# Performance work log

Measured on AMD Instinct MI355X. Metric: run time of the kernel, lower is better.

Reference implementation:

```python
import jax, jax.numpy as jnp
from jax import lax

D_MODEL = 1024
BATCH = 32
SEQ = 256
DEPTH = 2
DEC_BATCH = 8
DEC_SEQ = 1024
PAST_LEN = 256

GRID_W = 64
Q_BLOCK = 128
CHUNK = 128
HEAD_DIM = 64
ATTN_W = D_MODEL // 2
N_HEADS = ATTN_W // HEAD_DIM
N_KV_HEADS = N_HEADS // 4
KV_W = N_KV_HEADS * HEAD_DIM
LRU_W = D_MODEL // 4
LRU_BLOCKS = 4
LRU_BW = LRU_W // LRU_BLOCKS
CONV_W = 4
RG_C = 8.0
MLP_W = D_MODEL // 4
MLP_GROUPS = 4
MLP_GW = MLP_W // MLP_GROUPS
MIX_W = ATTN_W + LRU_W + MLP_W
IN_W = ATTN_W + 2 * KV_W + 2 * LRU_W + 2 * MLP_W
SPLITS = (ATTN_W, ATTN_W + KV_W, ATTN_W + 2 * KV_W,
          ATTN_W + 2 * KV_W + LRU_W, ATTN_W + 2 * KV_W + 2 * LRU_W)
D_FF = 4 * D_MODEL
ROPE_THETA = 10000.0
ALPHA = (2 * DEPTH) ** 0.25
BETA = (8 * DEPTH) ** -0.25
EPS = 1e-6


def _layernorm(x, g, b):
    xf = x.astype(jnp.float32)
    mu = jnp.mean(xf, -1, keepdims=True)
    var = jnp.mean(jnp.square(xf - mu), -1, keepdims=True)
    return ((xf - mu) * lax.rsqrt(var + EPS) * g + b).astype(x.dtype)


def _rmsnorm(x, g):
    xf = x.astype(jnp.float32)
    return (xf * lax.rsqrt(jnp.mean(xf * xf, -1, keepdims=True) + EPS) * g).astype(x.dtype)


def _axial_rope(x):
    L = x.shape[1]
    rows = L // GRID_W
    pos_row = jnp.repeat(jnp.arange(rows), GRID_W).astype(jnp.float32)
    pos_col = jnp.tile(jnp.arange(GRID_W), rows).astype(jnp.float32)
    n_f = HEAD_DIM // 4
    inv = ROPE_THETA ** (-jnp.arange(n_f, dtype=jnp.float32) / n_f)
    ang = jnp.concatenate([pos_row[:, None] * inv, pos_col[:, None] * inv], -1)
    cos = jnp.cos(ang)[None, :, None, :]
    sin = jnp.sin(ang)[None, :, None, :]
    x1 = x[..., 0::2].astype(jnp.float32)
    x2 = x[..., 1::2].astype(jnp.float32)
    o = jnp.stack([x1 * cos - x2 * sin, x1 * sin + x2 * cos], -1)
    return o.reshape(x.shape).astype(x.dtype)


def _block_attention(q, k, v):
    B, Lq = q.shape[:2]
    G = N_HEADS // N_KV_HEADS
    nb = Lq // Q_BLOCK
    qb = q.reshape(B, nb, Q_BLOCK, N_KV_HEADS, G, HEAD_DIM).transpose(1, 0, 2, 3, 4, 5)
    scale = HEAD_DIM ** -0.5

    def one_block(qblk):
        s = jnp.einsum('bqkgd,btkd->bkgqt', qblk, k).astype(jnp.float32) * scale
        p = jax.nn.softmax(s, axis=-1).astype(v.dtype)
        return jnp.einsum('bkgqt,btkd->bqkgd', p, v)

    o = lax.map(one_block, qb)
    return o.transpose(1, 0, 2, 3, 4, 5).reshape(B, Lq, ATTN_W)


def _dwconv(x, w, b):
    L = x.shape[1]
    left = (CONV_W - 1) // 2
    right = CONV_W - 1 - left
    xp = jnp.pad(x, ((0, 0), (left, right), (0, 0)))
    return sum(xp[:, j:j + L] * w[j] for j in range(CONV_W)) + b


def _rglru_dir(x, wa, ba, wx, bx, lam, h0):
    B, L, _ = x.shape
    xb = x.reshape(B, L, LRU_BLOCKS, LRU_BW)
    r = jax.nn.sigmoid((jnp.einsum('blnc,ncd->blnd', xb, wa).reshape(B, L, LRU_W) + ba).astype(jnp.float32))
    i = jax.nn.sigmoid((jnp.einsum('blnc,ncd->blnd', xb, wx).reshape(B, L, LRU_W) + bx).astype(jnp.float32))
    log_a = -RG_C * jax.nn.softplus(-lam.astype(jnp.float32)) * r
    a = jnp.exp(log_a)
    u = jnp.sqrt(-jnp.expm1(2.0 * log_a)) * i * x.astype(jnp.float32)

    def combine(e1, e2):
        a1, b1 = e1
        a2, b2 = e2
        return a1 * a2, a2 * b1 + b2

    A, Bc = lax.associative_scan(combine, (a, u), axis=1)
    h = A * h0.astype(jnp.float32)[:, None, :] + Bc
    return h, h[:, -1]


def _rglru_bidir(x, lp, h0):
    hf, sf = _rglru_dir(x, lp['wa'][0], lp['ba'][0], lp['wx'][0], lp['bx'][0], lp['lam'][0], h0[:, 0])
    hb, sb = _rglru_dir(jnp.flip(x, 1), lp['wa'][1], lp['ba'][1], lp['wx'][1], lp['bx'][1],
                        lp['lam'][1], h0[:, 1])
    y = (hf + jnp.flip(hb, 1)).astype(x.dtype)
    return y, jnp.stack([sf, sb], 1).astype(x.dtype)


def _chunk_gmlp(zm, lp):
    z = jax.nn.gelu(zm)
    u, v = z[..., :MLP_W], z[..., MLP_W:]
    v = _layernorm(v, lp['mlp_g'], lp['mlp_b'])
    B, L, _ = v.shape
    vb = v.reshape(B, L // CHUNK, CHUNK, MLP_GROUPS, MLP_GW)
    s = jnp.einsum('gpq,bnqgc->bnpgc', lp['ws'], vb) + lp['bs'].T[None, None, :, :, None]
    return u * s.reshape(B, L, MLP_W)


def _mixer(h, lp, ctx):
    B, L, _ = h.shape
    z = h @ lp['w_in']
    q, k, v, xr, gr, zm = jnp.split(z, SPLITS, axis=-1)
    q = _rmsnorm(q.reshape(B, L, N_HEADS, HEAD_DIM), lp['q_g'])
    k = _rmsnorm(k.reshape(B, L, N_KV_HEADS, HEAD_DIM), lp['k_g'])
    v = v.reshape(B, L, N_KV_HEADS, HEAD_DIM)
    if ctx is None:
        attn = _block_attention(q, k, v)
        h0 = jnp.zeros((B, 2, LRU_W), h.dtype)
    else:
        ck, cv, cs = ctx
        keys = jnp.concatenate([ck, _axial_rope(k)], axis=1)
        vals = jnp.concatenate([cv, v], axis=1)
        attn = _block_attention(_axial_rope(q), keys, vals)
        h0 = cs
    xc = _dwconv(xr, lp['conv_w'], lp['conv_b'])
    y_lru, s_fin = _rglru_bidir(xc, lp, h0)
    y_lru = y_lru * jax.nn.gelu(gr)
    y_mlp = _chunk_gmlp(zm, lp)
    out = jnp.concatenate([attn, y_lru, y_mlp], axis=-1) @ lp['w_out']
    return out, k, v, s_fin


def _layer(x, mod, lp, ctx):
    sh1, sc1, g1, sh2, sc2, g2 = jnp.split(mod, 6, axis=-1)
    out, k, v, s = _mixer(x * (1 + sc1) + sh1, lp, ctx)
    x = _layernorm(ALPHA * x + g1 * out, lp['ln1_g'], lp['ln1_b'])
    hff = x * (1 + sc2) + sh2
    f = jnp.square(jax.nn.relu(hff @ lp['w_ff1'] + lp['b_ff1'])) @ lp['w_ff2'] + lp['b_ff2']
    x = _layernorm(ALPHA * x + g2 * f, lp['ln2_g'], lp['ln2_b'])
    return x, k, v, s


def setup_inputs(seed: int = 0) -> dict:
    key = jax.random.key(seed)
    ks = jax.random.split(key, 40)
    nrm = lambda i, shape, s: jax.random.normal(ks[i], shape, jnp.float32) * s
    a8 = jax.random.uniform(ks[20], (DEPTH, 2, LRU_W), jnp.float32, 0.9, 0.999)
    sig = a8 ** (1.0 / RG_C)
    lam = jnp.log(sig) - jnp.log1p(-sig)
    return {
        "x_prompt": nrm(0, (BATCH, SEQ, D_MODEL), 1.0),
        "x_sample": nrm(1, (DEC_BATCH, DEC_SEQ, D_MODEL), 1.0),
        "c": nrm(2, (DEC_BATCH, D_MODEL), 1.0),
        "cache_k": nrm(3, (DEC_BATCH, DEPTH, PAST_LEN, N_KV_HEADS, HEAD_DIM), 1.0),
        "cache_v": nrm(4, (DEC_BATCH, DEPTH, PAST_LEN, N_KV_HEADS, HEAD_DIM), 1.0),
        "state_lru": nrm(5, (DEC_BATCH, DEPTH, 2, LRU_W), 0.5),
        "c_ctx": nrm(6, (D_MODEL,), 1.0),
        "w_ada": nrm(7, (DEPTH, D_MODEL, 6 * D_MODEL), 0.5 * D_MODEL ** -0.5),
        "b_ada": nrm(8, (DEPTH, 6 * D_MODEL), 0.02),
        "w_in": nrm(9, (DEPTH, D_MODEL, IN_W), D_MODEL ** -0.5),
        "q_norm_g": 1.0 + nrm(10, (DEPTH, HEAD_DIM), 0.02),
        "k_norm_g": 1.0 + nrm(11, (DEPTH, HEAD_DIM), 0.02),
        "conv_w": nrm(12, (DEPTH, CONV_W, LRU_W), CONV_W ** -0.5),
        "conv_b": nrm(13, (DEPTH, LRU_W), 0.02),
        "lru_wa": nrm(14, (DEPTH, 2, LRU_BLOCKS, LRU_BW, LRU_BW), LRU_BW ** -0.5),
        "lru_ba": nrm(15, (DEPTH, 2, LRU_W), 0.02),
        "lru_wx": nrm(16, (DEPTH, 2, LRU_BLOCKS, LRU_BW, LRU_BW), LRU_BW ** -0.5),
        "lru_bx": nrm(17, (DEPTH, 2, LRU_W), 0.02),
        "lru_lam": lam,
        "mlp_norm_g": 1.0 + nrm(18, (DEPTH, MLP_W), 0.02),
        "mlp_norm_b": nrm(19, (DEPTH, MLP_W), 0.02),
        "mlp_ws": nrm(21, (DEPTH, MLP_GROUPS, CHUNK, CHUNK), 0.5 * CHUNK ** -0.5),
        "mlp_bs": 1.0 + nrm(22, (DEPTH, MLP_GROUPS, CHUNK), 0.02),
        "w_out": nrm(23, (DEPTH, MIX_W, D_MODEL), BETA * MIX_W ** -0.5),
        "ln1_g": 1.0 + nrm(24, (DEPTH, D_MODEL), 0.02),
        "ln1_b": nrm(25, (DEPTH, D_MODEL), 0.02),
        "w_ff1": nrm(26, (DEPTH, D_MODEL, D_FF), D_MODEL ** -0.5),
        "b_ff1": nrm(27, (DEPTH, D_FF), 0.02),
        "w_ff2": nrm(28, (DEPTH, D_FF, D_MODEL), BETA * D_FF ** -0.5),
        "b_ff2": nrm(29, (DEPTH, D_MODEL), 0.02),
        "ln2_g": 1.0 + nrm(30, (DEPTH, D_MODEL), 0.02),
        "ln2_b": nrm(31, (DEPTH, D_MODEL), 0.02),
    }


def reference(x_prompt, x_sample, c, cache_k, cache_v, state_lru, c_ctx, w_ada, b_ada, w_in,
              q_norm_g, k_norm_g, conv_w, conv_b, lru_wa, lru_ba, lru_wx, lru_bx, lru_lam,
              mlp_norm_g, mlp_norm_b, mlp_ws, mlp_bs, w_out, ln1_g, ln1_b, w_ff1, b_ff1,
              w_ff2, b_ff2, ln2_g, ln2_b):
    y_prompt = x_prompt
    y_sample = x_sample
    new_k, new_v, new_s = [], [], []
    for l in range(DEPTH):
        lp = dict(w_in=w_in[l], q_g=q_norm_g[l], k_g=k_norm_g[l], conv_w=conv_w[l], conv_b=conv_b[l],
                  wa=lru_wa[l], ba=lru_ba[l], wx=lru_wx[l], bx=lru_bx[l], lam=lru_lam[l],
                  mlp_g=mlp_norm_g[l], mlp_b=mlp_norm_b[l], ws=mlp_ws[l], bs=mlp_bs[l],
                  w_out=w_out[l], ln1_g=ln1_g[l], ln1_b=ln1_b[l], w_ff1=w_ff1[l], b_ff1=b_ff1[l],
                  w_ff2=w_ff2[l], b_ff2=b_ff2[l], ln2_g=ln2_g[l], ln2_b=ln2_b[l])
        mod_ctx = (jax.nn.silu(c_ctx) @ w_ada[l] + b_ada[l])[None, None, :]
        mod_lat = (jax.nn.silu(c) @ w_ada[l] + b_ada[l])[:, None, :]
        y_prompt, k_l, v_l, s_l = _layer(y_prompt, mod_ctx, lp, None)
        new_k.append(k_l)
        new_v.append(v_l)
        new_s.append(s_l)
        y_sample, _, _, _ = _layer(y_sample, mod_lat, lp,
                                   (cache_k[:, l], cache_v[:, l], state_lru[:, l]))
    new_cache_k = jnp.stack(new_k, axis=1)
    new_cache_v = jnp.stack(new_v, axis=1)
    new_state_lru = jnp.stack(new_s, axis=1)
    return (y_prompt, y_sample, new_cache_k, new_cache_v, new_state_lru)
```

## Files before the change

### kernel.hip

```cpp
#include <hip/hip_runtime.h>
#include <hip/hip_cooperative_groups.h>
#include <cstdio>
#include <cstdint>
namespace cg = cooperative_groups;

#ifndef MULTI_LAUNCH
#define MULTI_LAUNCH 0
#endif

typedef unsigned short bf16_t;
using bf16x8 = __attribute__((ext_vector_type(8))) short;
using f32x4 = __attribute__((ext_vector_type(4))) float;
#define DEV __device__ __forceinline__
#define VTID ((int)(threadIdx.x & 255))
#define VBID ((int)(blockIdx.x * 2 + (threadIdx.x >> 8)))
#define VNB ((int)(gridDim.x * 2))

constexpr int MT = 16384;
constexpr int NPHASE = 18;
constexpr size_t OFF_YK = 16777216, OFF_YV = OFF_YK + 2097152, OFF_ST = OFF_YV + 2097152;
constexpr float ALPHA = 1.41421356237f;
constexpr float QSCALE = 0.125f * 1.4426950408889634f;
constexpr int SMEM_BYTES = 131072;

struct Params {
  const float *x_prompt, *x_sample, *c, *cache_k, *cache_v, *state_lru, *c_ctx, *w_ada, *b_ada, *w_in,
      *q_g, *k_g, *conv_w, *conv_b, *lru_wa, *lru_ba, *lru_wx, *lru_bx, *lru_lam, *mlp_g, *mlp_b, *mlp_ws, *mlp_bs,
      *w_out, *ln1_g, *ln1_b, *w_ff1, *b_ff1, *w_ff2, *b_ff2, *ln2_g, *ln2_b;
  float* out;
  bf16_t *wt_in, *wt_out, *wt_ff1, *wt_ff2, *wt_lru;
  float *mod, *rope;
  bf16_t *abuf;
  bf16_t *zf;
  float *au;
  bf16_t *kb_lat, *vt_lat;
  bf16_t *kb_ctx, *vt_ctx;
  unsigned *bar;
};

union U8 { uint4 u; bf16x8 v; bf16_t h[8]; unsigned w[4]; };

DEV float bf2f(bf16_t h) { return __uint_as_float(((unsigned)h) << 16); }
DEV bf16_t f2bf(float f) { unsigned u = __float_as_uint(f); u += 0x7fffu + ((u >> 16) & 1u); return (bf16_t)(u >> 16); }
DEV unsigned pack2(float a, float b) { unsigned r; asm volatile("v_cvt_pk_bf16_f32 %0, %1, %2" : "=v"(r) : "v"(a), "v"(b)); return r; }
DEV float gelu_t(float x) { float y = 0.7978845608028654f * (x + 0.044715f * x * x * x); float t = 1.f - 2.f / (1.f + __expf(2.f * y)); return 0.5f * x * (1.f + t); }
DEV float sigmoidf_(float x) { return 1.f / (1.f + __expf(-x)); }
DEV int cond_of(int m) { return m < 8192 ? 0 : 1 + ((m - 8192) >> 10); }
DEV f32x4 mfma16(bf16x8 a, bf16x8 b, f32x4 c) { return __builtin_amdgcn_mfma_f32_16x16x32_bf16(a, b, c, 0, 0, 0); }
DEV float wave_sum(float v) {
#pragma unroll
  for (int o = 32; o >= 1; o >>= 1) v += __shfl_xor(v, o);
  return v;
}

DEV void transpose_tile(const float* __restrict__ src, bf16_t* __restrict__ dst, int lds_, int ldd, char* smem) {
  float* T = (float*)smem;
  const int tid = VTID;
#pragma unroll
  for (int i = 0; i < 4; ++i) {
    int k = (tid >> 4) + 16 * i, n4 = (tid & 15) * 4;
    float4 v = *(const float4*)(src + (size_t)k * lds_ + n4);
    T[k * 65 + n4 + 0] = v.x; T[k * 65 + n4 + 1] = v.y; T[k * 65 + n4 + 2] = v.z; T[k * 65 + n4 + 3] = v.w;
  }
  __syncthreads();
#pragma unroll
  for (int i = 0; i < 2; ++i) {
    int n = (tid >> 3) + 32 * i, k8 = (tid & 7) * 8;
    U8 o;
#pragma unroll
    for (int j = 0; j < 4; ++j) o.w[j] = pack2(T[(k8 + 2 * j) * 65 + n], T[(k8 + 2 * j + 1) * 65 + n]);
    *(uint4*)(dst + (size_t)n * ldd + k8) = o.u;
  }
  __syncthreads();
}
DEV void transpose_w(const float* __restrict__ W, bf16_t* __restrict__ Wt, int K, int N, int tk, int tn, char* smem) {
  transpose_tile(W + (size_t)(tk * 64) * N + tn * 64, Wt + (size_t)(tn * 64) * K + tk * 64, N, K, smem);
}

DEV void phase0(const Params& p, char* smem) {
  const int tid = VTID;
  const int NT0 = 192 + 2 * 2768, NITEMS = NT0 + 128 + 64 + 2;
  for (int it = VBID; it < NITEMS; it += VNB) {
    if (it < 192) {
      const int l = it / 96, n0 = (it % 96) * 64;
      float* s = (float*)smem;
      float* red = s + 9 * 1024;
      for (int idx = tid; idx < 9 * 1024; idx += 256) {
        int c = idx >> 10, k = idx & 1023;
        float v = (c == 0) ? p.c_ctx[k] : p.c[(c - 1) * 1024 + k];
        s[idx] = v / (1.f + __expf(-v));
      }
      __syncthreads();
      const int kq = tid >> 6, n = tid & 63;
      float acc[9];
#pragma unroll
      for (int c = 0; c < 9; ++c) acc[c] = 0.f;
      const float* wp = p.w_ada + ((size_t)l * 1024 + kq * 256) * 6144 + n0 + n;
#pragma unroll 4
      for (int k = 0; k < 256; ++k) {
        float wv = wp[(size_t)k * 6144];
#pragma unroll
        for (int c = 0; c < 9; ++c) acc[c] += s[c * 1024 + kq * 256 + k] * wv;
      }
#pragma unroll
      for (int c = 0; c < 9; ++c) red[(kq * 9 + c) * 64 + n] = acc[c];
      __syncthreads();
      for (int idx = tid; idx < 576; idx += 256) {
        int c = idx >> 6, nn = idx & 63;
        float v = red[(0 * 9 + c) * 64 + nn] + red[(1 * 9 + c) * 64 + nn] + red[(2 * 9 + c) * 64 + nn] + red[(3 * 9 + c) * 64 + nn] +
                  p.b_ada[l * 6144 + n0 + nn];
        p.mod[((size_t)l * 9 + c) * 6144 + n0 + nn] = v;
      }
      __syncthreads();
    } else if (it >= NT0 && it < NT0 + 128) {
      const int j = it - NT0, tt = j & 3, kvh = (j >> 2) & 1, l = (j >> 3) & 1, b = j >> 4;
      transpose_tile(p.cache_v + ((size_t)(b * 2 + l) * 256 + tt * 64) * 128 + kvh * 64, p.vt_lat + ((size_t)((l * 8 + b) * 2 + kvh) * 64) * 1280 + tt * 64, 128, 1280, smem);
    } else if (it >= NT0 + 128 && it < NT0 + 192) {
      const int j = it - NT0 - 128;
#pragma unroll
      for (int i = 0; i < 4; ++i) {
        const int e = (j * 1024 + i * 256 + tid) * 8;
        const int d = e & 63, kvh = (e >> 6) & 1, t = (e >> 7) & 255, l = (e >> 15) & 1, b = e >> 16;
        const float4 a0 = *(const float4*)(p.cache_k + e), a1 = *(const float4*)(p.cache_k + e + 4);
        U8 o; o.w[0] = pack2(a0.x, a0.y); o.w[1] = pack2(a0.z, a0.w); o.w[2] = pack2(a1.x, a1.y); o.w[3] = pack2(a1.z, a1.w);
        *(uint4*)(p.kb_lat + ((size_t)((l * 8 + b) * 2 + kvh) * 1280 + t) * 64 + d) = o.u;
      }
    } else if (it >= NT0 + 192) {
      if (it == NT0 + 192)
      for (int idx = tid; idx < 1024; idx += 256) {
        int pp = idx >> 4, f = idx & 15;
        float inv = powf(10000.f, -(float)f / 16.f);
        float ang = (float)pp * inv;
        float nrev = rintf(ang * 0.15915494309189535f);
        float r = fmaf(-nrev, 6.28125f, ang);
        r = fmaf(-nrev, 0.0019353071795864769f, r);
        p.rope[idx * 2 + 0] = __cosf(r);
        p.rope[idx * 2 + 1] = __sinf(r);
      }
    } else {
      int t = it - 192;
      const int l = t / 2768, r = t % 2768;
      if (r < 448) transpose_w(p.w_in + (size_t)l * 1024 * 1792, p.wt_in + (size_t)l * 1792 * 1024, 1024, 1792, r / 28, r % 28, smem);
      else if (r < 704) { int i = r - 448; transpose_w(p.w_out + (size_t)l * 1024 * 1024, p.wt_out + (size_t)l * 1024 * 1024, 1024, 1024, i / 16, i % 16, smem); }
      else if (r < 1728) { int i = r - 704; transpose_w(p.w_ff1 + (size_t)l * 1024 * 4096, p.wt_ff1 + (size_t)l * 4096 * 1024, 1024, 4096, i / 64, i % 64, smem); }
      else if (r < 2752) { int i = r - 1728; transpose_w(p.w_ff2 + (size_t)l * 4096 * 1024, p.wt_ff2 + (size_t)l * 1024 * 4096, 4096, 1024, i / 16, i % 16, smem); }
      else {
        int idx = r - 2752;
        int dir = idx >> 3, blk = (idx >> 1) & 3, mat = idx & 1;
        const float* src = (mat == 0 ? p.lru_wa : p.lru_wx) + (size_t)(((l * 2 + dir) * 4 + blk)) * 4096;
        bf16_t* dst = p.wt_lru + (size_t)((((l * 2 + dir) * 4 + blk) * 2 + mat)) * 4096;
        transpose_tile(src, dst, 64, 64, smem);
      }
    }
  }
}

DEV void ln_mod_phase(const Params& p, int l, int mode) {
  const int lane = threadIdx.x & 63, w = threadIdx.x >> 6;
  const float* lg = nullptr; const float* lb = nullptr;
  if (mode == 1) { lg = p.ln2_g + (l - 1) * 1024; lb = p.ln2_b + (l - 1) * 1024; }
  else if (mode == 2) { lg = p.ln1_g + l * 1024; lb = p.ln1_b + l * 1024; }
  else if (mode == 3) { lg = p.ln2_g + l * 1024; lb = p.ln2_b + l * 1024; }
  const int shoff = (mode == 2) ? 3072 : 0;
  for (int m = blockIdx.x * 8 + w; m < MT; m += gridDim.x * 8) {
    const float* src;
    if (mode == 0) src = (m < 8192) ? p.x_prompt + (size_t)m * 1024 : p.x_sample + (size_t)(m - 8192) * 1024;
    else src = p.out + (size_t)m * 1024;
    float4 v[4];
#pragma unroll
    for (int i = 0; i < 4; ++i) v[i] = *(const float4*)(src + i * 256 + lane * 4);
    if (mode != 0) {
      float s = 0.f;
#pragma unroll
      for (int i = 0; i < 4; ++i) s += v[i].x + v[i].y + v[i].z + v[i].w;
      const float mean = wave_sum(s) * (1.f / 1024.f);
      float s2 = 0.f;
#pragma unroll
      for (int i = 0; i < 4; ++i) { float a = v[i].x - mean, b = v[i].y - mean, c = v[i].z - mean, d = v[i].w - mean; s2 += a * a + b * b + c * c + d * d; }
      const float rstd = rsqrtf(wave_sum(s2) * (1.f / 1024.f) + 1e-6f);
#pragma unroll
      for (int i = 0; i < 4; ++i) {
        float4 g = *(const float4*)(lg + i * 256 + lane * 4), b = *(const float4*)(lb + i * 256 + lane * 4);
        v[i].x = (v[i].x - mean) * rstd * g.x + b.x; v[i].y = (v[i].y - mean) * rstd * g.y + b.y;
        v[i].z = (v[i].z - mean) * rstd * g.z + b.z; v[i].w = (v[i].w - mean) * rstd * g.w + b.w;
        *(float4*)(p.out + (size_t)m * 1024 + i * 256 + lane * 4) = v[i];
      }
    }
    if (mode != 3) {
      const float* md = p.mod + ((size_t)l * 9 + cond_of(m)) * 6144 + shoff;
#pragma unroll
      for (int i = 0; i < 4; ++i) {
        float4 sh = *(const float4*)(md + i * 256 + lane * 4), sc = *(const float4*)(md + 1024 + i * 256 + lane * 4);
        uint2 o;
        o.x = pack2(v[i].x * (1.f + sc.x) + sh.x, v[i].y * (1.f + sc.y) + sh.y);
        o.y = pack2(v[i].z * (1.f + sc.z) + sh.z, v[i].w * (1.f + sc.w) + sh.w);
        *(uint2*)(p.abuf + (size_t)m * 1024 + i * 256 + lane * 4) = o;
      }
    }
  }
}

#define LAS3 __attribute__((address_space(3)))
namespace g8 {
// ... 124 lines not shown
      for (int b = 0; b < 2; ++b)
#pragma unroll
        for (int m = 0; m < 4; ++m)
#pragma unroll
          for (int n = 0; n < 2; ++n) acc[a][b][m][n] = (f32x4){0.f, 0.f, 0.f, 0.f};
    cpm = npm; cpn = npn; cA = nA; cB = nB; ++ui;
  }
  PG8_WAIT_V(0);
  if (wr == 0) PG8_BAR;
  PG8_BAR;
#undef PG8_SA
#undef PG8_SB
#undef PG8_STAGE
#undef PG8_LDA
#undef PG8_LDB
#undef PG8_MMA
#undef PG8_WAIT_V
#undef PG8_WAIT_L
#undef PG8_BAR
#undef PG8_SCHED
}

DEV void rope8(float (&v)[8], int d0, int prow, int pcol, const float* __restrict__ rope) {
  const int pp = (d0 < 32) ? prow : pcol;
#pragma unroll
  for (int i = 0; i < 4; ++i) {
    const int f = ((d0 >> 1) + i) & 15;
    const float cs = rope[(pp * 16 + f) * 2], sn = rope[(pp * 16 + f) * 2 + 1];
    const float x1 = v[2 * i], x2 = v[2 * i + 1];
    v[2 * i] = x1 * cs - x2 * sn; v[2 * i + 1] = x1 * sn + x2 * cs;
  }
}

DEV void prep_token_row(const Params& p, int l, int m, int lane) {
  bf16_t* zr = p.zf + (size_t)m * 1792;
  const bool lat = m >= 8192;
  const int pos = lat ? ((m - 8192) & 1023) : (m & 255);
  const int prow = pos >> 6, pcol = pos & 63;
  const int d0 = (lane & 7) * 8;
  {
    U8 u; u.u = *(const uint4*)(zr + lane * 8);
    float v[8]; float ss = 0.f;
#pragma unroll
    for (int j = 0; j < 8; ++j) { v[j] = bf2f(u.h[j]); ss += v[j] * v[j]; }
    ss += __shfl_xor(ss, 1); ss += __shfl_xor(ss, 2); ss += __shfl_xor(ss, 4);
    const float rinv = rsqrtf(ss * (1.f / 64.f) + 1e-6f);
#pragma unroll
    for (int j = 0; j < 8; ++j) v[j] = v[j] * rinv * p.q_g[l * 64 + d0 + j];
    if (lat) rope8(v, d0, prow, pcol, p.rope);
#pragma unroll
    for (int j = 0; j < 4; ++j) u.w[j] = pack2(v[2 * j] * QSCALE, v[2 * j + 1] * QSCALE);
    *(uint4*)(zr + lane * 8) = u.u;
  }
  {
    const int col = lane < 32 ? 512 + lane * 8 : 1024 + (lane - 32) * 8;
    U8 u; u.u = *(const uint4*)(zr + col);
    float v[8]; float ss = 0.f;
#pragma unroll
    for (int j = 0; j < 8; ++j) { v[j] = bf2f(u.h[j]); ss += v[j] * v[j]; }
    ss += __shfl_xor(ss, 1); ss += __shfl_xor(ss, 2); ss += __shfl_xor(ss, 4);
    if (lane < 16) {
      const float rinv = rsqrtf(ss * (1.f / 64.f) + 1e-6f);
#pragma unroll
      for (int j = 0; j < 8; ++j) v[j] = v[j] * rinv * p.k_g[l * 64 + d0 + j];
      if (!lat) {
        float* o = p.out + OFF_YK + ((((size_t)(m >> 8)) * 2 + l) * 256 + pos) * 128 + lane * 8;
        *(float4*)o = make_float4(v[0], v[1], v[2], v[3]); *(float4*)(o + 4) = make_float4(v[4], v[5], v[6], v[7]);
      } else rope8(v, d0, prow, pcol, p.rope);
#pragma unroll
      for (int j = 0; j < 4; ++j) u.w[j] = pack2(v[2 * j], v[2 * j + 1]);
      const int kvh = lane >> 3;
      bf16_t* kd = lat ? p.kb_lat + ((size_t)((l * 8 + ((m - 8192) >> 10)) * 2 + kvh) * 1280 + 256 + pos) * 64 + d0
                       : p.kb_ctx + ((size_t)((m >> 8) * 2 + kvh) * 256 + pos) * 64 + d0;
      *(uint4*)kd = u.u;
    } else if (lane < 32) {
      if (!lat) {
        float* o = p.out + OFF_YV + ((((size_t)(m >> 8)) * 2 + l) * 256 + pos) * 128 + (lane - 16) * 8;
        *(float4*)o = make_float4(v[0], v[1], v[2], v[3]); *(float4*)(o + 4) = make_float4(v[4], v[5], v[6], v[7]);
      }
      const int kvh = (lane - 16) >> 3;
      bf16_t* vd; int T;
      if (lat) { T = 1280; vd = p.vt_lat + ((size_t)((l * 8 + ((m - 8192) >> 10)) * 2 + kvh) * 64 + d0) * 1280 + 256 + pos; }
      else { T = 256; vd = p.vt_ctx + ((size_t)((m >> 8) * 2 + kvh) * 64 + d0) * 256 + pos; }
#pragma unroll
      for (int j = 0; j < 8; ++j) vd[(size_t)j * T] = u.h[j];
    } else {
#pragma unroll
      for (int j = 0; j < 4; ++j) u.w[j] = pack2(gelu_t(v[2 * j]), gelu_t(v[2 * j + 1]));
      *(uint4*)(zr + col) = u.u;
    }
  }
  {
    const int col = 1280 + lane * 8;
    U8 u; u.u = *(const uint4*)(zr + col);
    float v[8]; float s = 0.f;
#pragma unroll
    for (int j = 0; j < 8; ++j) { v[j] = gelu_t(bf2f(u.h[j])); s += v[j]; }
#pragma unroll
    for (int o = 1; o <= 16; o <<= 1) s += __shfl_xor(s, o);
    const float mean = s * (1.f / 256.f);
    float s2 = 0.f;
#pragma unroll
    for (int j = 0; j < 8; ++j) { float d = v[j] - mean; s2 += d * d; }
#pragma unroll
    for (int o = 1; o <= 16; o <<= 1) s2 += __shfl_xor(s2, o);
    if (lane >= 32) {
      const float rstd = rsqrtf(s2 * (1.f / 256.f) + 1e-6f);
      const int ch = (lane - 32) * 8;
#pragma unroll
      for (int j = 0; j < 8; ++j) v[j] = (v[j] - mean) * rstd * p.mlp_g[l * 256 + ch + j] + p.mlp_b[l * 256 + ch + j];
    }
#pragma unroll
    for (int j = 0; j < 4; ++j) u.w[j] = pack2(v[2 * j], v[2 * j + 1]);
    *(uint4*)(zr + col) = u.u;
  }
}

template <bool REV>
DEV void tile_scan(float (&a)[4][4], float (&u)[4][4], int lane) {
  const int q = lane >> 4;
  float C = 0.f, CP = 1.f;
  const int src1 = (REV ? lane + 16 : lane - 16) & 63;
  const int src2 = (REV ? lane + 32 : lane - 32) & 63;
  const int srcT = (lane & 15) + (REV ? 0 : 48);
  const bool c1 = REV ? (q <= 2) : (q >= 1);
  const bool c2 = REV ? (q <= 1) : (q >= 2);
  const bool first = REV ? (q == 3) : (q == 0);
// ... 96 lines not shown
    float a[4][4], u[4][4];
#pragma unroll
    for (int mt = 0; mt < 4; ++mt)
#pragma unroll
      for (int r = 0; r < 4; ++r) {
        const int t = mt * 16 + q * 4 + r;
        const float rg = sigmoidf_(acc[0][mt][j][r] + ba), ig = sigmoidf_(acc[1][mt][j][r] + bx);
        const float la = cdec * rg;
        a[mt][r] = __expf(la);
        u[mt][r] = sqrtf(-expm1f(2.f * la)) * ig * xcf[t * 64 + ch];
      }
    if (dir == 0) tile_scan<false>(a, u, lane); else tile_scan<true>(a, u, lane);
#pragma unroll
    for (int mt = 0; mt < 4; ++mt)
#pragma unroll
      for (int r = 0; r < 4; ++r) {
        const size_t m = m0 + mt * 16 + q * 4 + r;
        PCp[m * 256 + Cg] = a[mt][r]; HLp[m * 256 + Cg] = u[mt][r];
      }
  }
  __syncthreads();
}

DEV void attn_item(const Params& p, int l, int it, char* sm) {
  const int tid = threadIdx.x, lane = tid & 63, w = tid >> 6, q = lane >> 4, c15 = lane & 15;
  int h, ms, nkt, T; const bf16_t* Kg; const bf16_t* Vg;
  if (it < 512) {
    const int b = it >> 6, qb = it & 7; h = (it >> 3) & 7; ms = 8192 + b * 1024 + qb * 128; nkt = 10; T = 1280;
    Kg = p.kb_lat + (size_t)((l * 8 + b) * 2 + (h >> 2)) * 1280 * 64; Vg = p.vt_lat + (size_t)((l * 8 + b) * 2 + (h >> 2)) * 64 * 1280;
  } else {
    const int i2 = it - 512, b = i2 >> 4, qb = i2 & 1; h = (i2 >> 1) & 7; ms = b * 256 + qb * 128; nkt = 2; T = 256;
    Kg = p.kb_ctx + (size_t)(b * 2 + (h >> 2)) * 256 * 64; Vg = p.vt_ctx + (size_t)(b * 2 + (h >> 2)) * 64 * 256;
  }
  bf16_t* Pw = (bf16_t*)(sm + 73728) + w * 16 * 136;
  const int kc0 = tid, kc1 = tid + 512;
  const int vd0 = tid >> 4, vk = (tid & 15) * 8;
  const bf16_t* vg0 = Vg + (size_t)vd0 * T + vk;
  const bf16_t* vg1 = Vg + (size_t)(vd0 + 32) * T + vk;
  uint4 rk0, rk1, rv0, rv1;
#define ATT_LOAD(kt) do { rk0 = *(const uint4*)(Kg + (size_t)(kt) * 8192 + kc0 * 8); rk1 = *(const uint4*)(Kg + (size_t)(kt) * 8192 + kc1 * 8); \
    rv0 = *(const uint4*)(vg0 + (kt) * 128); rv1 = *(const uint4*)(vg1 + (kt) * 128); } while (0)
#define ATT_STORE(buf) do { bf16_t* Ks_ = (bf16_t*)(sm + (buf) * 36864); bf16_t* Vs_ = Ks_ + 9216; \
    *(uint4*)(Ks_ + (kc0 >> 3) * 72 + (kc0 & 7) * 8) = rk0; *(uint4*)(Ks_ + (kc1 >> 3) * 72 + (kc1 & 7) * 8) = rk1; \
    *(uint4*)(Vs_ + vd0 * 136 + vk) = rv0; *(uint4*)(Vs_ + (vd0 + 32) * 136 + vk) = rv1; } while (0)
  ATT_LOAD(0);
  const int mq = ms + w * 16;
  bf16x8 qf[2];
#pragma unroll
  for (int s = 0; s < 2; ++s) qf[s] = *(const bf16x8*)(p.zf + (size_t)(mq + c15) * 1792 + h * 64 + s * 32 + q * 8);
  ATT_STORE(0);
  if (nkt > 1) ATT_LOAD(1);
  __syncthreads();
  f32x4 o[4];
  float mrow[4], lrow[4];
#pragma unroll
  for (int j = 0; j < 4; ++j) { o[j] = f32x4{0.f, 0.f, 0.f, 0.f}; mrow[j] = -1e30f; lrow[j] = 0.f; }
  for (int kt = 0; kt < nkt; ++kt) {
    const int cur = kt & 1;
    const bf16_t* Ks = (const bf16_t*)(sm + cur * 36864);
    const bf16_t* Vs = Ks + 9216;
    f32x4 s4[8];
#pragma unroll
    for (int jn = 0; jn < 8; ++jn) {
      s4[jn] = f32x4{0.f, 0.f, 0.f, 0.f};
#pragma unroll
      for (int s = 0; s < 2; ++s) {
        const bf16x8 kb = *(const bf16x8*)(Ks + (jn * 16 + c15) * 72 + s * 32 + q * 8);
        s4[jn] = mfma16(qf[s], kb, s4[jn]);
      }
    }
#pragma unroll
    for (int r = 0; r < 4; ++r) {
      float mx = fmaxf(fmaxf(fmaxf(s4[0][r], s4[1][r]), fmaxf(s4[2][r], s4[3][r])), fmaxf(fmaxf(s4[4][r], s4[5][r]), fmaxf(s4[6][r], s4[7][r])));
      mx = fmaxf(mx, __shfl_xor(mx, 1)); mx = fmaxf(mx, __shfl_xor(mx, 2)); mx = fmaxf(mx, __shfl_xor(mx, 4)); mx = fmaxf(mx, __shfl_xor(mx, 8));
      const float mnew = fmaxf(mrow[r], mx);
      const float alpha = __builtin_amdgcn_exp2f(mrow[r] - mnew);
      mrow[r] = mnew;
      float ls = lrow[r] * alpha;
#pragma unroll
      for (int jn = 0; jn < 4; ++jn) o[jn][r] *= alpha;
#pragma unroll
      for (int jn = 0; jn < 8; jn += 2) {
        const float p0 = __builtin_amdgcn_exp2f(s4[jn][r] - mnew), p1 = __builtin_amdgcn_exp2f(s4[jn + 1][r] - mnew);
        ls += p0 + p1;
        const unsigned pk = pack2(p0, p1);
        Pw[(q * 4 + r) * 136 + jn * 16 + c15] = (bf16_t)(pk & 0xffffu);
        Pw[(q * 4 + r) * 136 + (jn + 1) * 16 + c15] = (bf16_t)(pk >> 16);
      }
      lrow[r] = ls;
    }
    __builtin_amdgcn_wave_barrier();
    bf16x8 pf[4];
#pragma unroll
    for (int s = 0; s < 4; ++s) pf[s] = *(const bf16x8*)(Pw + c15 * 136 + s * 32 + q * 8);
#pragma unroll
    for (int jn = 0; jn < 4; ++jn)
#pragma unroll
      for (int s = 0; s < 4; ++s) {
        const bf16x8 vb = *(const bf16x8*)(Vs + (jn * 16 + c15) * 136 + s * 32 + q * 8);
        o[jn] = mfma16(pf[s], vb, o[jn]);
      }
    if (kt + 1 < nkt) {
      ATT_STORE(cur ^ 1);
      if (kt + 2 < nkt) ATT_LOAD(kt + 2);
    }
    __syncthreads();
  }
#undef ATT_LOAD
#undef ATT_STORE
#pragma unroll
  for (int r = 0; r < 4; ++r) {
    float lt = lrow[r];
    lt += __shfl_xor(lt, 1); lt += __shfl_xor(lt, 2); lt += __shfl_xor(lt, 4); lt += __shfl_xor(lt, 8);
    const float inv = 1.f / lt;
    const size_t m = mq + q * 4 + r;
#pragma unroll
    for (int jn = 0; jn < 4; ++jn) p.abuf[m * 1024 + h * 64 + jn * 16 + c15] = f2bf(o[jn][r] * inv);
  }
}

DEV void gmlp_item(const Params& p, int l, int it, char* smem) {
  const int tid = VTID, lane = tid & 63, w = tid >> 6, q = lane >> 4, c15 = lane & 15;
  const int chunk = it >> 2, g = it & 3, m0 = chunk * 128;
  bf16_t* vt = (bf16_t*)smem;
#pragma unroll
  for (int i = 0; i < 4; ++i) {
    const int id = tid + 256 * i, qq = id >> 3, cc = id & 7;
    U8 v; v.u = *(const uint4*)(p.zf + (size_t)(m0 + qq) * 1792 + 1536 + g * 64 + cc * 8);
#pragma unroll
    for (int j = 0; j < 8; ++j) vt[(cc * 8 + j) * 136 + qq] = v.h[j];
  }
  __syncthreads();
  f32x4 acc[2][4];
#pragma unroll
  for (int i = 0; i < 2; ++i)
#pragma unroll
    for (int jn = 0; jn < 4; ++jn) acc[i][jn] = f32x4{0.f, 0.f, 0.f, 0.f};
  const float* wsg = p.mlp_ws + (size_t)(l * 4 + g) * 16384;
#pragma unroll
  for (int s = 0; s < 4; ++s) {
    U8 af[2];
#pragma unroll
    for (int i = 0; i < 2; ++i) {
      const float* ap = wsg + (w * 32 + i * 16 + c15) * 128 + s * 32 + q * 8;
      const float4 a0 = *(const float4*)ap, a1 = *(const float4*)(ap + 4);
      af[i].w[0] = pack2(a0.x, a0.y); af[i].w[1] = pack2(a0.z, a0.w); af[i].w[2] = pack2(a1.x, a1.y); af[i].w[3] = pack2(a1.z, a1.w);
    }
#pragma unroll
    for (int jn = 0; jn < 4; ++jn) {
      const bf16x8 bb = *(const bf16x8*)(vt + (jn * 16 + c15) * 136 + s * 32 + q * 8);
#pragma unroll
      for (int i = 0; i < 2; ++i) acc[i][jn] = mfma16(af[i].v, bb, acc[i][jn]);
    }
  }
#pragma unroll
  for (int i = 0; i < 2; ++i)
#pragma unroll
    for (int r = 0; r < 4; ++r) {
      const int pp = w * 32 + i * 16 + q * 4 + r;
      const size_t m = m0 + pp;
      const float bsv = p.mlp_bs[(l * 4 + g) * 128 + pp];
#pragma unroll
      for (int jn = 0; jn < 4; ++jn) {
        const int c = jn * 16 + c15;
        const float uu = bf2f(p.zf[m * 1792 + 1280 + g * 64 + c]);
        p.abuf[m * 1024 + 768 + g * 64 + c] = f2bf(uu * (acc[i][jn][r] + bsv));
      }
    }
  __syncthreads();
}

DEV void lru_apply_item(const Params& p, int l, int ti) {
  const int C = VTID;
  const int m0 = ti * 64;
  int ms, L, b; bool lat = m0 >= 8192;
  if (!lat) { ms = m0 & ~255; L = 256; b = m0 >> 8; } else { ms = 8192 + ((m0 - 8192) & ~1023); L = 1024; b = (m0 - 8192) >> 10; }
  const int k = (m0 - ms) >> 6, nt = L >> 6;
  const float* PCf = p.au; const float* HLf = p.au + (size_t)MT * 256;
  const float* PCb = p.au + (size_t)2 * MT * 256; const float* HLb = p.au + (size_t)3 * MT * 256;
  float cf = lat ? p.state_lru[((size_t)(b * 2 + l) * 2 + 0) * 256 + C] : 0.f;
  float cb = lat ? p.state_lru[((size_t)(b * 2 + l) * 2 + 1) * 256 + C] : 0.f;
  {
    float pc[15], hl[15];
#pragma unroll
    for (int i = 0; i < 15; ++i) {
      const bool act = i < k;
      const size_t e = (size_t)(ms + 64 * i + 63) * 256 + C;
      pc[i] = act ? PCf[e] : 1.f; hl[i] = act ? HLf[e] : 0.f;
    }
#pragma unroll
    for (int i = 0; i < 15; ++i) cf = pc[i] * cf + hl[i];
  }
  {
    float pc[15], hl[15];
#pragma unroll
    for (int i = 0; i < 15; ++i) {
      const int tix = nt - 1 - i;
      const bool act = tix > k;
      const size_t e = (size_t)(ms + 64 * tix) * 256 + C;
      pc[i] = act ? PCb[e] : 1.f; hl[i] = act ? HLb[e] : 0.f;
    }
#pragma unroll
    for (int i = 0; i < 15; ++i) cb = pc[i] * cb + hl[i];
  }
  float hf_last = 0.f, hb_first = 0.f;
#pragma unroll 8
  for (int t = 0; t < 64; ++t) {
    const size_t m = m0 + t;
    const float hf = PCf[m * 256 + C] * cf + HLf[m * 256 + C];
    const float hb = PCb[m * 256 + C] * cb + HLb[m * 256 + C];
    const float g = bf2f(p.zf[m * 1792 + 1024 + C]);
    p.abuf[m * 1024 + 512 + C] = f2bf((hf + hb) * g);
    if (t == 0) hb_first = hb;
    if (t == 63) hf_last = hf;
  }
  if (!lat) {
    if (k == nt - 1) p.out[OFF_ST + ((size_t)(b * 2 + l) * 2 + 0) * 256 + C] = hf_last;
    if (k == 0) p.out[OFF_ST + ((size_t)(b * 2 + l) * 2 + 1) * 256 + C] = hb_first;
  }
}

DEV void mixer_phase(const Params& p, int l, char* smem_raw, char* smem) {
  for (int it = blockIdx.x; it < 1024; it += gridDim.x) attn_item(p, l, it, smem_raw);
  const int NITEMS = 256 + 512;
  for (int it = VBID; it < NITEMS; it += VNB) {
    if (it < 256) lru_apply_item(p, l, it);
    else gmlp_item(p, l, it - 256, smem);
  }
}

DEV void prep_phase_full(const Params& p, int l, char* smem) {
  const int NITEMS = 1024 + 4096;
  for (int it = VBID; it < NITEMS; it += VNB) {
    if (it < 1024) lru_gate_item(p, l, it, smem);
    else prep_token_row(p, l, (it - 1024) * 4 + (VTID >> 6), VTID & 63);
  }
}


#define XB_TMO      128
#define XB_XCNT(j)  (256  + 64 * (j))
#define XB_XSUB(j)  (1280 + 64 * (j))
#define XB_XGEN(j)  (2304 + 64 * (j))
#define XB_TOP      3328
#define XB_TOPGEN   3392
#define XCD_BAR_WORDS 3456
#define XB_SPIN_CAP (1u << 18)
#define LAS __attribute__((address_space(3)))
DEV unsigned xb_ld(unsigned* p) { return __hip_atomic_load(p, __ATOMIC_RELAXED, __HIP_MEMORY_SCOPE_AGENT); }
DEV unsigned xb_add(unsigned* p, unsigned v) { return __hip_atomic_fetch_add(p, v, __ATOMIC_RELAXED, __HIP_MEMORY_SCOPE_AGENT); }
DEV unsigned xb_xcc_id() { return (unsigned)__builtin_amdgcn_s_getreg((3 << 11) | 20) & 0xFu; }
#define XB_SPIN(cond, bar) do { unsigned _sp = 0; while (cond) { __builtin_amdgcn_s_sleep(1); \
    if ((++_sp & 255u) == 0u) { if (xb_ld(&(bar)[XB_TMO])) break; if (_sp > XB_SPIN_CAP) { atomicAdd(&(bar)[XB_TMO], 1u); break; } } } } while (0)
struct XcdBarrier { unsigned* bar; unsigned x; volatile LAS unsigned* st; };
DEV XcdBarrier xcd_barrier_post(unsigned* bar, volatile LAS unsigned* st) {
  XcdBarrier b; b.bar = bar; b.x = xb_xcc_id(); b.st = st;
  if (threadIdx.x == 0) (void)xb_add(&bar[XB_XCNT(b.x)], 1u);
  return b;
}
DEV void xcd_barrier_complete(unsigned* bar, unsigned x, unsigned& nloc, unsigned& nx) {
  const unsigned G = gridDim.x * gridDim.y * gridDim.z;
  unsigned sum, cnt, mine, sp = 0u;
  for (;;) {
    sum = 0u; cnt = 0u; mine = 0u;
#pragma unroll
    for (unsigned j = 0; j < 16; ++j) { const unsigned c = xb_ld(&bar[XB_XCNT(j)]); sum += c; cnt += (c > 0u) ? 1u : 0u; mine = (j == x) ? c : mine; }
    if (sum == G) break;
    __builtin_amdgcn_s_sleep(1);
// ... 107 lines not shown
```

Baseline: 1.531 ms.

## Restructure attention softmax in registers, prefetch row loads, split LRU apply, vectorise adaLN

Several independent changes. Attention now computes S^T so the softmax probabilities stay in registers and feed the PV MFMA directly, instead of going through an LDS round trip. The output store becomes packed and vectorised. LayerNorm/modulation and token-prep loops software-prefetch the next row's data, and the LRU apply work is split into half-tiles to double parallelism. The adaLN GEMV uses float4 weight loads with shuffle reductions, and fast reciprocal replaces division in gelu and sigmoid, with a small accuracy risk from the approximate reciprocal.

```diff
diff --git a/kernel.hip b/kernel.hip
--- a/kernel.hip
+++ b/kernel.hip
@@ -43,8 +43,8 @@
 DEV float bf2f(bf16_t h) { return __uint_as_float(((unsigned)h) << 16); }
 DEV bf16_t f2bf(float f) { unsigned u = __float_as_uint(f); u += 0x7fffu + ((u >> 16) & 1u); return (bf16_t)(u >> 16); }
 DEV unsigned pack2(float a, float b) { unsigned r; asm volatile("v_cvt_pk_bf16_f32 %0, %1, %2" : "=v"(r) : "v"(a), "v"(b)); return r; }
-DEV float gelu_t(float x) { float y = 0.7978845608028654f * (x + 0.044715f * x * x * x); float t = 1.f - 2.f / (1.f + __expf(2.f * y)); return 0.5f * x * (1.f + t); }
-DEV float sigmoidf_(float x) { return 1.f / (1.f + __expf(-x)); }
+DEV float gelu_t(float x) { float y = 0.7978845608028654f * (x + 0.044715f * x * x * x); float t = 1.f - 2.f * __builtin_amdgcn_rcpf(1.f + __expf(2.f * y)); return 0.5f * x * (1.f + t); }
+DEV float sigmoidf_(float x) { return __builtin_amdgcn_rcpf(1.f + __expf(-x)); }
 DEV int cond_of(int m) { return m < 8192 ? 0 : 1 + ((m - 8192) >> 10); }
 DEV f32x4 mfma16(bf16x8 a, bf16x8 b, f32x4 c) { return __builtin_amdgcn_mfma_f32_16x16x32_bf16(a, b, c, 0, 0, 0); }
 DEV float wave_sum(float v) {
@@ -91,19 +91,32 @@
         s[idx] = v / (1.f + __expf(-v));
       }
       __syncthreads();
-      const int kq = tid >> 6, n = tid & 63;
-      float acc[9];
-#pragma unroll
-      for (int c = 0; c < 9; ++c) acc[c] = 0.f;
-      const float* wp = p.w_ada + ((size_t)l * 1024 + kq * 256) * 6144 + n0 + n;
-#pragma unroll 4
-      for (int k = 0; k < 256; ++k) {
-        float wv = wp[(size_t)k * 6144];
-#pragma unroll
-        for (int c = 0; c < 9; ++c) acc[c] += s[c * 1024 + kq * 256 + k] * wv;
-      }
-#pragma unroll
-      for (int c = 0; c < 9; ++c) red[(kq * 9 + c) * 64 + n] = acc[c];
+      const int w = tid >> 6, lane = tid & 63, cq = lane & 15, ks = lane >> 4;
+      const int kbase = (w * 4 + ks) * 64;
+      float acc[9][4];
+#pragma unroll
+      for (int c = 0; c < 9; ++c) { acc[c][0] = 0.f; acc[c][1] = 0.f; acc[c][2] = 0.f; acc[c][3] = 0.f; }
+      const float* wp = p.w_ada + ((size_t)l * 1024 + kbase) * 6144 + n0 + cq * 4;
+      for (int kb = 0; kb < 64; kb += 16) {
+        float4 wv[16];
+#pragma unroll
+        for (int j = 0; j < 16; ++j) wv[j] = *(const float4*)(wp + (size_t)(kb + j) * 6144);
+#pragma unroll
+        for (int j = 0; j < 16; ++j)
+#pragma unroll
+          for (int c = 0; c < 9; ++c) {
+            const float sv = s[c * 1024 + kbase + kb + j];
+            acc[c][0] += sv * wv[j].x; acc[c][1] += sv * wv[j].y; acc[c][2] += sv * wv[j].z; acc[c][3] += sv * wv[j].w;
+          }
+      }
+#pragma unroll
+      for (int c = 0; c < 9; ++c)
+#pragma unroll
+        for (int e = 0; e < 4; ++e) {
+          float a = acc[c][e];
+          a += __shfl_xor(a, 16); a += __shfl_xor(a, 32);
+          if (ks == 0) red[(w * 9 + c) * 64 + cq * 4 + e] = a;
+        }
       __syncthreads();
       for (int idx = tid; idx < 576; idx += 256) {
         int c = idx >> 6, nn = idx & 63;
@@ -162,13 +175,24 @@
   else if (mode == 2) { lg = p.ln1_g + l * 1024; lb = p.ln1_b + l * 1024; }
   else if (mode == 3) { lg = p.ln2_g + l * 1024; lb = p.ln2_b + l * 1024; }
   const int shoff = (mode == 2) ? 3072 : 0;
-  for (int m = blockIdx.x * 8 + w; m < MT; m += gridDim.x * 8) {
-    const float* src;
-    if (mode == 0) src = (m < 8192) ? p.x_prompt + (size_t)m * 1024 : p.x_sample + (size_t)(m - 8192) * 1024;
-    else src = p.out + (size_t)m * 1024;
+  const int mstride = gridDim.x * 8;
+  float4 nv[4];
+  {
+    const int m = blockIdx.x * 8 + w;
+    const float* src = (mode == 0) ? ((m < 8192) ? p.x_prompt + (size_t)m * 1024 : p.x_sample + (size_t)(m - 8192) * 1024) : p.out + (size_t)m * 1024;
+#pragma unroll
+    for (int i = 0; i < 4; ++i) nv[i] = *(const float4*)(src + i * 256 + lane * 4);
+  }
+  for (int m = blockIdx.x * 8 + w; m < MT; m += mstride) {
     float4 v[4];
 #pragma unroll
-    for (int i = 0; i < 4; ++i) v[i] = *(const float4*)(src + i * 256 + lane * 4);
+    for (int i = 0; i < 4; ++i) v[i] = nv[i];
+    {
+      const int mn = (m + mstride < MT) ? m + mstride : m;
+      const float* src = (mode == 0) ? ((mn < 8192) ? p.x_prompt + (size_t)mn * 1024 : p.x_sample + (size_t)(mn - 8192) * 1024) : p.out + (size_t)mn * 1024;
+#pragma unroll
+      for (int i = 0; i < 4; ++i) nv[i] = *(const float4*)(src + i * 256 + lane * 4);
+    }
     if (mode != 0) {
       float s = 0.f;
 #pragma unroll
@@ -359,14 +383,14 @@
   }
 }
 
-DEV void prep_token_row(const Params& p, int l, int m, int lane) {
+DEV void prep_token_row(const Params& p, int l, int m, int lane, uint4 c1, uint4 c2, uint4 c3) {
   bf16_t* zr = p.zf + (size_t)m * 1792;
   const bool lat = m >= 8192;
   const int pos = lat ? ((m - 8192) & 1023) : (m & 255);
   const int prow = pos >> 6, pcol = pos & 63;
   const int d0 = (lane & 7) * 8;
   {
-    U8 u; u.u = *(const uint4*)(zr + lane * 8);
+    U8 u; u.u = c1;
     float v[8]; float ss = 0.f;
 #pragma unroll
     for (int j = 0; j < 8; ++j) { v[j] = bf2f(u.h[j]); ss += v[j] * v[j]; }
@@ -381,7 +405,7 @@
   }
   {
     const int col = lane < 32 ? 512 + lane * 8 : 1024 + (lane - 32) * 8;
-    U8 u; u.u = *(const uint4*)(zr + col);
+    U8 u; u.u = c2;
     float v[8]; float ss = 0.f;
 #pragma unroll
     for (int j = 0; j < 8; ++j) { v[j] = bf2f(u.h[j]); ss += v[j] * v[j]; }
@@ -419,7 +443,7 @@
   }
   {
     const int col = 1280 + lane * 8;
-    U8 u; u.u = *(const uint4*)(zr + col);
+    U8 u; u.u = c3;
     float v[8]; float s = 0.f;
 #pragma unroll
     for (int j = 0; j < 8; ++j) { v[j] = gelu_t(bf2f(u.h[j])); s += v[j]; }
@@ -582,7 +606,6 @@
     const int i2 = it - 512, b = i2 >> 4, qb = i2 & 1; h = (i2 >> 1) & 7; ms = b * 256 + qb * 128; nkt = 2; T = 256;
     Kg = p.kb_ctx + (size_t)(b * 2 + (h >> 2)) * 256 * 64; Vg = p.vt_ctx + (size_t)(b * 2 + (h >> 2)) * 64 * 256;
   }
-  bf16_t* Pw = (bf16_t*)(sm + 73728) + w * 16 * 136;
   const int kc0 = tid, kc1 = tid + 512;
   const int vd0 = tid >> 4, vk = (tid & 15) * 8;
   const bf16_t* vg0 = Vg + (size_t)vd0 * T + vk;
@@ -602,9 +625,9 @@
   if (nkt > 1) ATT_LOAD(1);
   __syncthreads();
   f32x4 o[4];
-  float mrow[4], lrow[4];
-#pragma unroll
-  for (int j = 0; j < 4; ++j) { o[j] = f32x4{0.f, 0.f, 0.f, 0.f}; mrow[j] = -1e30f; lrow[j] = 0.f; }
+  float mrow = -1e30f, lrow = 0.f;
+#pragma unroll
+  for (int j = 0; j < 4; ++j) o[j] = f32x4{0.f, 0.f, 0.f, 0.f};
   for (int kt = 0; kt < nkt; ++kt) {
     const int cur = kt & 1;
     const bf16_t* Ks = (const bf16_t*)(sm + cur * 36864);
@@ -616,39 +639,40 @@
 #pragma unroll
       for (int s = 0; s < 2; ++s) {
         const bf16x8 kb = *(const bf16x8*)(Ks + (jn * 16 + c15) * 72 + s * 32 + q * 8);
-        s4[jn] = mfma16(qf[s], kb, s4[jn]);
-      }
-    }
-#pragma unroll
-    for (int r = 0; r < 4; ++r) {
-      float mx = fmaxf(fmaxf(fmaxf(s4[0][r], s4[1][r]), fmaxf(s4[2][r], s4[3][r])), fmaxf(fmaxf(s4[4][r], s4[5][r]), fmaxf(s4[6][r], s4[7][r])));
-      mx = fmaxf(mx, __shfl_xor(mx, 1)); mx = fmaxf(mx, __shfl_xor(mx, 2)); mx = fmaxf(mx, __shfl_xor(mx, 4)); mx = fmaxf(mx, __shfl_xor(mx, 8));
-      const float mnew = fmaxf(mrow[r], mx);
-      const float alpha = __builtin_amdgcn_exp2f(mrow[r] - mnew);
-      mrow[r] = mnew;
-      float ls = lrow[r] * alpha;
-#pragma unroll
-      for (int jn = 0; jn < 4; ++jn) o[jn][r] *= alpha;
-#pragma unroll
-      for (int jn = 0; jn < 8; jn += 2) {
-        const float p0 = __builtin_amdgcn_exp2f(s4[jn][r] - mnew), p1 = __builtin_amdgcn_exp2f(s4[jn + 1][r] - mnew);
-        ls += p0 + p1;
-        const unsigned pk = pack2(p0, p1);
-        Pw[(q * 4 + r) * 136 + jn * 16 + c15] = (bf16_t)(pk & 0xffffu);
-        Pw[(q * 4 + r) * 136 + (jn + 1) * 16 + c15] = (bf16_t)(pk >> 16);
-      }
-      lrow[r] = ls;
-    }
-    __builtin_amdgcn_wave_barrier();
-    bf16x8 pf[4];
-#pragma unroll
-    for (int s = 0; s < 4; ++s) pf[s] = *(const bf16x8*)(Pw + c15 * 136 + s * 32 + q * 8);
+        s4[jn] = mfma16(kb, qf[s], s4[jn]);
+      }
+    }
+    float mx = s4[0][0];
+#pragma unroll
+    for (int jn = 0; jn < 8; ++jn)
+#pragma unroll
+      for (int r = 0; r < 4; ++r) mx = fmaxf(mx, s4[jn][r]);
+    mx = fmaxf(mx, __shfl_xor(mx, 16)); mx = fmaxf(mx, __shfl_xor(mx, 32));
+    const float mnew = fmaxf(mrow, mx);
+    const float alpha = __builtin_amdgcn_exp2f(mrow - mnew);
+    mrow = mnew;
+    float ls = 0.f;
+#pragma unroll
+    for (int jn = 0; jn < 8; ++jn)
+#pragma unroll
+      for (int r = 0; r < 4; ++r) { const float pv = __builtin_amdgcn_exp2f(s4[jn][r] - mnew); s4[jn][r] = pv; ls += pv; }
+    lrow = lrow * alpha + ls;
+#pragma unroll
+    for (int jn = 0; jn < 4; ++jn) { o[jn][0] *= alpha; o[jn][1] *= alpha; o[jn][2] *= alpha; o[jn][3] *= alpha; }
+    U8 pb[4];
+#pragma unroll
+    for (int ks = 0; ks < 4; ++ks) {
+      pb[ks].w[0] = pack2(s4[2 * ks][0], s4[2 * ks][1]); pb[ks].w[1] = pack2(s4[2 * ks][2], s4[2 * ks][3]);
+      pb[ks].w[2] = pack2(s4[2 * ks + 1][0], s4[2 * ks + 1][1]); pb[ks].w[3] = pack2(s4[2 * ks + 1][2], s4[2 * ks + 1][3]);
+    }
 #pragma unroll
     for (int jn = 0; jn < 4; ++jn)
 #pragma unroll
-      for (int s = 0; s < 4; ++s) {
-        const bf16x8 vb = *(const bf16x8*)(Vs + (jn * 16 + c15) * 136 + s * 32 + q * 8);
-        o[jn] = mfma16(pf[s], vb, o[jn]);
+      for (int ks = 0; ks < 4; ++ks) {
+        const bf16_t* vp = Vs + (jn * 16 + c15) * 136 + ks * 32 + q * 4;
+        const uint2 lo = *(const uint2*)vp, hi = *(const uint2*)(vp + 16);
+        U8 va; va.w[0] = lo.x; va.w[1] = lo.y; va.w[2] = hi.x; va.w[3] = hi.y;
+        o[jn] = mfma16(va.v, pb[ks].v, o[jn]);
       }
     if (kt + 1 < nkt) {
       ATT_STORE(cur ^ 1);
@@ -658,14 +682,14 @@
   }
 #undef ATT_LOAD
 #undef ATT_STORE
-#pragma unroll
-  for (int r = 0; r < 4; ++r) {
-    float lt = lrow[r];
-    lt += __shfl_xor(lt, 1); lt += __shfl_xor(lt, 2); lt += __shfl_xor(lt, 4); lt += __shfl_xor(lt, 8);
-    const float inv = 1.f / lt;
-    const size_t m = mq + q * 4 + r;
-#pragma unroll
-    for (int jn = 0; jn < 4; ++jn) p.abuf[m * 1024 + h * 64 + jn * 16 + c15] = f2bf(o[jn][r] * inv);
+  float lt = lrow;
+  lt += __shfl_xor(lt, 16); lt += __shfl_xor(lt, 32);
+  const float inv = 1.f / lt;
+  bf16_t* orow = p.abuf + (size_t)(mq + c15) * 1024 + h * 64 + q * 4;
+#pragma unroll
+  for (int jn = 0; jn < 4; ++jn) {
+    uint2 ov; ov.x = pack2(o[jn][0] * inv, o[jn][1] * inv); ov.y = pack2(o[jn][2] * inv, o[jn][3] * inv);
+    *(uint2*)(orow + jn * 16) = ov;
   }
 }
 
@@ -720,8 +744,9 @@
   __syncthreads();
 }
 
-DEV void lru_apply_item(const Params& p, int l, int ti) {
+DEV void lru_apply_item(const Params& p, int l, int ti2) {
   const int C = VTID;
+  const int ti = ti2 >> 1, th = (ti2 & 1) * 32;
   const int m0 = ti * 64;
   int ms, L, b; bool lat = m0 >= 8192;
   if (!lat) { ms = m0 & ~255; L = 256; b = m0 >> 8; } else { ms = 8192 + ((m0 - 8192) & ~1023); L = 1024; b = (m0 - 8192) >> 10; }
@@ -754,8 +779,8 @@
     for (int i = 0; i < 15; ++i) cb = pc[i] * cb + hl[i];
   }
   float hf_last = 0.f, hb_first = 0.f;
-#pragma unroll 8
-  for (int t = 0; t < 64; ++t) {
+#pragma unroll 16
+  for (int t = th; t < th + 32; ++t) {
     const size_t m = m0 + t;
     const float hf = PCf[m * 256 + C] * cf + HLf[m * 256 + C];
     const float hb = PCb[m * 256 + C] * cb + HLb[m * 256 + C];
@@ -765,25 +790,32 @@
     if (t == 63) hf_last = hf;
   }
   if (!lat) {
-    if (k == nt - 1) p.out[OFF_ST + ((size_t)(b * 2 + l) * 2 + 0) * 256 + C] = hf_last;
-    if (k == 0) p.out[OFF_ST + ((size_t)(b * 2 + l) * 2 + 1) * 256 + C] = hb_first;
+    if (k == nt - 1 && th == 32) p.out[OFF_ST + ((size_t)(b * 2 + l) * 2 + 0) * 256 + C] = hf_last;
+    if (k == 0 && th == 0) p.out[OFF_ST + ((size_t)(b * 2 + l) * 2 + 1) * 256 + C] = hb_first;
   }
 }
 
 DEV void mixer_phase(const Params& p, int l, char* smem_raw, char* smem) {
   for (int it = blockIdx.x; it < 1024; it += gridDim.x) attn_item(p, l, it, smem_raw);
-  const int NITEMS = 256 + 512;
+  const int NITEMS = 512 + 512;
   for (int it = VBID; it < NITEMS; it += VNB) {
-    if (it < 256) lru_apply_item(p, l, it);
-    else gmlp_item(p, l, it - 256, smem);
+    if (it < 512) lru_apply_item(p, l, it);
+    else gmlp_item(p, l, it - 512, smem);
   }
 }
 
 DEV void prep_phase_full(const Params& p, int l, char* smem) {
-  const int NITEMS = 1024 + 4096;
-  for (int it = VBID; it < NITEMS; it += VNB) {
-    if (it < 1024) lru_gate_item(p, l, it, smem);
-    else prep_token_row(p, l, (it - 1024) * 4 + (VTID >> 6), VTID & 63);
+  for (int it = VBID; it < 1024; it += VNB) lru_gate_item(p, l, it, smem);
+  const int lane = threadIdx.x & 63, mstride = gridDim.x * 8;
+  int m = blockIdx.x * 8 + (threadIdx.x >> 6);
+  const int c2off = lane < 32 ? 512 + lane * 8 : 1024 + (lane - 32) * 8;
+  uint4 n1, n2, n3;
+  { const bf16_t* zr = p.zf + (size_t)m * 1792; n1 = *(const uint4*)(zr + lane * 8); n2 = *(const uint4*)(zr + c2off); n3 = *(const uint4*)(zr + 1280 + lane * 8); }
+  for (; m < MT; m += mstride) {
+    const uint4 c1 = n1, c2 = n2, c3 = n3;
+    const int mn = (m + mstride < MT) ? m + mstride : m;
+    { const bf16_t* zr = p.zf + (size_t)mn * 1792; n1 = *(const uint4*)(zr + lane * 8); n2 = *(const uint4*)(zr + c2off); n3 = *(const uint4*)(zr + 1280 + lane * 8); }
+    prep_token_row(p, l, m, lane, c1, c2, c3);
   }
 }
 
```

New measurement: 1.454 ms. 5.1% less time.
